# Performance work log

Measured on AMD Instinct MI355X. Metric: run time of the kernel, lower is better.

## Reference

```python
"""One layer of a hybrid autoregressive decoder trunk (Hymba-style parallel head groups).

Inputs:
  x          (BATCH, SEQ, D_MODEL) float32  residual stream
  p          (DEPTH, BATCH, SEQ, 256) float32 per-layer input embeddings
  positions  (BATCH, SEQ) int32 absolute token positions (used by rotary)
  plus all learned parameters (leading DEPTH axis).
Output: (BATCH, SEQ, D_MODEL).

Per layer (DeepNorm post-norm):
  h   = x @ W_in  -> [q | k | v | conv_a | conv_gate]
  att = sliding-window GQA (window 128, per-head sinks, partial rotary) on q,k,v
  cnv = Conformer conv group: GLU -> causal depthwise conv(31) -> LayerNorm -> swish
  x   = LN1(alpha * x + concat(att, cnv) @ W_out)
  r   = alpha * x + PEER(x)
  x   = LN2(r + sigmoid(r @ W_gate) * (p[i] @ W_ple))
"""
import jax, jax.numpy as jnp
from jax import lax

D_MODEL = 1024
BATCH = 16
SEQ = 2048
DEPTH = 1

N_Q_HEADS = 8
N_KV_HEADS = 2
HEAD_DIM = 64
ATTN_WIDTH = N_Q_HEADS * HEAD_DIM
KV_WIDTH = N_KV_HEADS * HEAD_DIM
WINDOW = 128
BLOCK = 128
ROPE_THETA = 500000.0
ROPE_DIM = HEAD_DIM // 4
CONV_WIDTH = D_MODEL - ATTN_WIDTH
CONV_WIDTH_K = 31
MIX_WIDTH = ATTN_WIDTH + CONV_WIDTH
IN_WIDTH = ATTN_WIDTH + 2 * KV_WIDTH + 2 * CONV_WIDTH
PEER_HEADS = 8
N_KEYS = 128
N_EXPERTS = N_KEYS * N_KEYS
PEER_QUERY_DIM = 256
PEER_HALF = PEER_QUERY_DIM // 2
PEER_TOPK = 16
PEER_CHUNK = 128
PLE_DIM = 256
DEEPNORM_ALPHA = (2 * DEPTH) ** 0.25
DEEPNORM_BETA = (8 * DEPTH) ** -0.25
LN_EPS = 1e-5
NEG_INF = -1e30


def layer_norm(x, g, b):
    xf = x.astype(jnp.float32)
    mu = jnp.mean(xf, axis=-1, keepdims=True)
    var = jnp.mean(jnp.square(xf - mu), axis=-1, keepdims=True)
    y = (xf - mu) * lax.rsqrt(var + LN_EPS) * g.astype(jnp.float32) + b.astype(jnp.float32)
    return y.astype(x.dtype)


def partial_rotary(t, positions):
    half = ROPE_DIM // 2
    inv_freq = ROPE_THETA ** (-jnp.arange(half, dtype=jnp.float32) * (2.0 / ROPE_DIM))
    ang = positions.astype(jnp.float32)[..., None] * inv_freq
    cos = jnp.cos(ang)[:, :, None, :]
    sin = jnp.sin(ang)[:, :, None, :]
    tr = t[..., :ROPE_DIM].astype(jnp.float32)
    t1, t2 = tr[..., :half], tr[..., half:]
    rot = jnp.concatenate([t1 * cos - t2 * sin, t2 * cos + t1 * sin], axis=-1).astype(t.dtype)
    return jnp.concatenate([rot, t[..., ROPE_DIM:]], axis=-1)


def sliding_window_attention(q, k, v, sinks):
    b, s = q.shape[0], q.shape[1]
    nb = s // BLOCK
    g = N_Q_HEADS // N_KV_HEADS
    qb = q.reshape(b, nb, BLOCK, N_KV_HEADS, g, HEAD_DIM)

    def band(t):
        tp = jnp.pad(t, ((0, 0), (BLOCK, 0), (0, 0), (0, 0)))
        tp = tp.reshape(b, nb + 1, BLOCK, N_KV_HEADS, HEAD_DIM)
        return jnp.concatenate([tp[:, :-1], tp[:, 1:]], axis=2)

    kb, vb = band(k), band(v)
    scores = jnp.einsum('bnqkgd,bnskd->bnkgqs', qb, kb).astype(jnp.float32) * (HEAD_DIM ** -0.5)
    qi = jnp.arange(BLOCK)[:, None]
    si = jnp.arange(2 * BLOCK)[None, :]
    diff = qi + BLOCK - si
    blk = jnp.arange(nb)[:, None, None]
    valid = (diff >= 0) & (diff < WINDOW) & (blk * BLOCK - BLOCK + si[None] >= 0)
    scores = jnp.where(valid[None, :, None, None], scores, NEG_INF)
    sink = sinks.astype(jnp.float32).reshape(1, 1, N_KV_HEADS, g, 1, 1)
    m = jnp.maximum(jnp.max(scores, axis=-1, keepdims=True), sink)
    e = jnp.exp(scores - m)
    denom = jnp.sum(e, axis=-1, keepdims=True) + jnp.exp(sink - m)
    probs = (e / denom).astype(v.dtype)
    out = jnp.einsum('bnkgqs,bnskd->bnqkgd', probs, vb)
    return out.reshape(b, s, ATTN_WIDTH)


def conv_group(a, gate, conv_w, conv_b, ln_g, ln_b):
    h = a * jax.nn.sigmoid(gate)
    h = lax.conv_general_dilated(
        h, conv_w[:, None, :].astype(h.dtype), window_strides=(1,),
        padding=((CONV_WIDTH_K - 1, 0),),
        dimension_numbers=('NWC', 'WIO', 'NWC'),
        feature_group_count=CONV_WIDTH) + conv_b
    h = layer_norm(h, ln_g, ln_b)
    return jax.nn.silu(h)


def peer(x, w_query, sub_keys, u_table, v_table):
    b, s, d = x.shape
    t = b * s
    xt = x.reshape(t, d)
    q = (xt @ w_query).reshape(t, PEER_HEADS, 2, PEER_HALF)
    sc = jnp.einsum('thpc,hpnc->thpn', q, sub_keys).astype(jnp.float32)
    top_s, top_i = lax.top_k(sc, PEER_TOPK)
    cand = top_s[:, :, 0, :, None] + top_s[:, :, 1, None, :]
    best_s, best_c = lax.top_k(cand.reshape(t, PEER_HEADS, PEER_TOPK * PEER_TOPK), PEER_TOPK)
    i1 = jnp.take_along_axis(top_i[:, :, 0], best_c // PEER_TOPK, axis=-1)
    i2 = jnp.take_along_axis(top_i[:, :, 1], best_c % PEER_TOPK, axis=-1)
    n_chunks = t // PEER_CHUNK
    ids = (i1 * N_KEYS + i2).reshape(n_chunks, PEER_CHUNK, PEER_HEADS * PEER_TOPK)
    gates = jax.nn.softmax(best_s, axis=-1).astype(x.dtype).reshape(n_chunks, PEER_CHUNK, PEER_HEADS * PEER_TOPK)
    xc = xt.reshape(n_chunks, PEER_CHUNK, d)

    def chunk(args):
        xk, idk, gk = args
        u = jnp.take(u_table, idk, axis=0)
        h = jnp.einsum('cd,ced->ce', xk, u)
        act = jax.nn.gelu(h, approximate=False) * gk
        return jnp.einsum('ce,ced->cd', act, jnp.take(v_table, idk, axis=0))

    out = lax.map(chunk, (xc, ids, gates))
    return out.reshape(b, s, d)


def setup_inputs(seed: int = 0) -> dict:
    key = jax.random.key(seed)
    ks = jax.random.split(key, 24)
    f32 = jnp.float32
    nrm = lambda k, shape, scale: jax.random.normal(k, shape, f32) * scale
    x = jax.random.normal(ks[0], (BATCH, SEQ, D_MODEL), f32)
    p = jax.random.normal(ks[1], (DEPTH, BATCH, SEQ, PLE_DIM), f32)
    offsets = jax.random.randint(ks[2], (BATCH,), 0, 1024, dtype=jnp.int32)
    positions = (offsets[:, None] + jnp.arange(SEQ, dtype=jnp.int32)[None, :]).astype(jnp.int32)
    return {
        "x": x,
        "p": p,
        "positions": positions,
        "w_in": nrm(ks[3], (DEPTH, D_MODEL, IN_WIDTH), D_MODEL ** -0.5),
        "sinks": nrm(ks[4], (DEPTH, N_Q_HEADS), 0.5),
        "conv_w": nrm(ks[5], (DEPTH, CONV_WIDTH_K, CONV_WIDTH), CONV_WIDTH_K ** -0.5),
        "conv_b": nrm(ks[6], (DEPTH, CONV_WIDTH), 0.01),
        "conv_ln_g": 1.0 + nrm(ks[7], (DEPTH, CONV_WIDTH), 0.02),
        "conv_ln_b": nrm(ks[8], (DEPTH, CONV_WIDTH), 0.01),
        "w_out": nrm(ks[9], (DEPTH, MIX_WIDTH, D_MODEL), DEEPNORM_BETA * MIX_WIDTH ** -0.5),
        "ln1_g": 1.0 + nrm(ks[10], (DEPTH, D_MODEL), 0.02),
        "ln1_b": nrm(ks[11], (DEPTH, D_MODEL), 0.01),
        "peer_query": nrm(ks[12], (DEPTH, D_MODEL, PEER_HEADS * PEER_QUERY_DIM), D_MODEL ** -0.5),
        "peer_keys": nrm(ks[13], (DEPTH, PEER_HEADS, 2, N_KEYS, PEER_HALF), PEER_HALF ** -0.5),
        "peer_u": nrm(ks[14], (DEPTH, N_EXPERTS, D_MODEL), D_MODEL ** -0.5),
        "peer_v": nrm(ks[15], (DEPTH, N_EXPERTS, D_MODEL), DEEPNORM_BETA * PEER_HEADS ** -0.5),
        "ple_proj": nrm(ks[16], (DEPTH, PLE_DIM, D_MODEL), DEEPNORM_BETA * PLE_DIM ** -0.5),
        "ple_gate": nrm(ks[17], (DEPTH, D_MODEL, D_MODEL), D_MODEL ** -0.5),
        "ln2_g": 1.0 + nrm(ks[18], (DEPTH, D_MODEL), 0.02),
        "ln2_b": nrm(ks[19], (DEPTH, D_MODEL), 0.01),
    }


def reference(x, p, positions, w_in, sinks, conv_w, conv_b, conv_ln_g, conv_ln_b, w_out,
              ln1_g, ln1_b, peer_query, peer_keys, peer_u, peer_v, ple_proj, ple_gate,
              ln2_g, ln2_b):
    b, s, _ = x.shape
    splits = [ATTN_WIDTH, ATTN_WIDTH + KV_WIDTH, ATTN_WIDTH + 2 * KV_WIDTH,
              ATTN_WIDTH + 2 * KV_WIDTH + CONV_WIDTH]
    for i in range(DEPTH):
        h = x @ w_in[i]
        q, k, v, ca, cg = jnp.split(h, splits, axis=-1)
        q = partial_rotary(q.reshape(b, s, N_Q_HEADS, HEAD_DIM), positions)
        k = partial_rotary(k.reshape(b, s, N_KV_HEADS, HEAD_DIM), positions)
        v = v.reshape(b, s, N_KV_HEADS, HEAD_DIM)
        attn = sliding_window_attention(q, k, v, sinks[i])
        conv = conv_group(ca, cg, conv_w[i], conv_b[i], conv_ln_g[i], conv_ln_b[i])
        mixed = jnp.concatenate([attn, conv], axis=-1) @ w_out[i]
        x = layer_norm(DEEPNORM_ALPHA * x + mixed, ln1_g[i], ln1_b[i])
        r = DEEPNORM_ALPHA * x + peer(x, peer_query[i], peer_keys[i], peer_u[i], peer_v[i])
        e = jax.nn.sigmoid(r @ ple_gate[i]) * (p[i] @ ple_proj[i])
        x = layer_norm(r + e, ln2_g[i], ln2_b[i])
    return x
```

## Files before the change

### kernel.hip

```cpp
#include <hip/hip_runtime.h>
#include <stdint.h>
#include <cstdio>

typedef unsigned short bf16_t;
typedef short bf16x8 __attribute__((ext_vector_type(8)));
typedef float f32x4 __attribute__((ext_vector_type(4)));
typedef unsigned u32x4 __attribute__((ext_vector_type(4)));
typedef float f32x2 __attribute__((ext_vector_type(2)));
typedef long i64;

#define T_TOK 32768
#define SEQ 2048
#define DM 1024
#define INW 1792
#define ALPHA 1.189207115002721f
#define LN_EPS 1e-5f

__device__ __forceinline__ bf16_t f2bf(float f) {
    unsigned u = __float_as_uint(f);
    u += 0x7fffu + ((u >> 16) & 1u);
    return (bf16_t)(u >> 16);
}
__device__ __forceinline__ float bf2f(bf16_t b) { return __uint_as_float(((unsigned)b) << 16); }
__device__ __forceinline__ float bflo(unsigned w) { return __uint_as_float(w << 16); }
// ... 70 lines not shown
        *(u32x4*)(Wt + (size_t)nd * K + k0 + kc + 8) = o1;
    }
}
__device__ void cvt_wq_fold(const Params& p, unsigned char* smem) {
    for (int i = blockIdx.x * 256 + threadIdx.x; i < DM * 256; i += gridDim.x * 256) {
        const int d = i >> 8, c8 = (i & 255) * 8;
        const float gd = p.ln1_g[d];
        const f32x4 a = *(const f32x4*)(p.wq + (size_t)d * 2048 + c8), b = *(const f32x4*)(p.wq + (size_t)d * 2048 + c8 + 4);
        u32x4 o; o[0] = pack2(a[0] * gd, a[1] * gd); o[1] = pack2(a[2] * gd, a[3] * gd); o[2] = pack2(b[0] * gd, b[1] * gd); o[3] = pack2(b[2] * gd, b[3] * gd);
        *(u32x4*)(p.Wqb + (size_t)d * 2048 + c8) = o;
    }
    float* red = (float*)smem;
    const int lane = threadIdx.x & 63, wid = threadIdx.x >> 6;
    for (int cb = blockIdx.x; cb < 512; cb += gridDim.x) {
        f32x4 sg = {0.f, 0.f, 0.f, 0.f}, sb = {0.f, 0.f, 0.f, 0.f};
#pragma unroll
        for (int q = 0; q < 4; ++q) {
            const int d = threadIdx.x * 4 + q;
            const f32x4 v = *(const f32x4*)(p.wq + (size_t)d * 2048 + cb * 4);
            sg += v * p.ln1_g[d]; sb += v * p.ln1_b[d];
        }
        __syncthreads();
#pragma unroll
        for (int q = 0; q < 4; ++q) {
            const float a = wave_sum(sg[q]), b = wave_sum(sb[q]);
            if (lane == 0) { red[wid * 8 + q] = a; red[wid * 8 + 4 + q] = b; }
        }
        __syncthreads();
        if (threadIdx.x < 8) {
            const float t = (red[threadIdx.x] + red[8 + threadIdx.x]) + (red[16 + threadIdx.x] + red[24 + threadIdx.x]);
            p.wgb[(threadIdx.x >> 2) * 2048 + cb * 4 + (threadIdx.x & 3)] = t;
        }
    }
}
template <bool FOLD>
__device__ void cvt_table_fp8(const Params& p, const float* __restrict__ src, unsigned char* __restrict__ dst, bf16_t* __restrict__ scl, int rows) {
    const int lane = threadIdx.x & 63, wid = threadIdx.x >> 6;
    const int nw = gridDim.x * 4;
    for (int r0 = blockIdx.x * 4 + wid; r0 < rows; r0 += 4 * nw) {
        f32x4 v[4][4];
#pragma unroll
        for (int q = 0; q < 4; ++q) {
            const int r = (r0 + q * nw < rows) ? r0 + q * nw : r0;
            const float* sr = src + (size_t)r * DM + lane * 16;
#pragma unroll
            for (int k = 0; k < 4; ++k) v[q][k] = *(const f32x4*)(sr + 4 * k);
        }
        f32x4 gv[4], bv[4];
        if (FOLD) {
#pragma unroll
            for (int k = 0; k < 4; ++k) { gv[k] = *(const f32x4*)(p.ln1_g + lane * 16 + 4 * k); bv[k] = *(const f32x4*)(p.ln1_b + lane * 16 + 4 * k); }
        }
#pragma unroll
        for (int q = 0; q < 4; ++q) {
            const int r = r0 + q * nw;
            if (FOLD) {
                float cu = 0.f, bu = 0.f;
#pragma unroll
                for (int k = 0; k < 4; ++k) { bu += (bv[k][0] * v[q][k][0] + bv[k][1] * v[q][k][1]) + (bv[k][2] * v[q][k][2] + bv[k][3] * v[q][k][3]); v[q][k] = v[q][k] * gv[k]; cu += (v[q][k][0] + v[q][k][1]) + (v[q][k][2] + v[q][k][3]); }
                cu = wave_sum(cu); bu = wave_sum(bu);
                if (lane == 0 && r < rows) p.cb2[r] = pack2(cu, bu);
            }
            float m = 0.f;
#pragma unroll
            for (int k = 0; k < 4; ++k)
#pragma unroll
                for (int i = 0; i < 4; ++i) m = fmaxf(m, fabsf(v[q][k][i]));
#pragma unroll
            for (int o = 32; o >= 1; o >>= 1) m = fmaxf(m, __shfl_xor(m, o));
            int ex = (m > 0.f) ? (8 - (int)((__float_as_uint(m) >> 23) & 0xffu) + 127 - ((__float_as_uint(m) & 0x7fffffu) > 0x600000u ? 1 : 0)) : 0;
            ex = min(max(ex, -100), 100);
            const float sc = __uint_as_float((unsigned)(127 + ex) << 23);
            u32x4 w;
#pragma unroll
            for (int k = 0; k < 4; ++k)
                w[k] = __builtin_amdgcn_cvt_pk_fp8_f32(v[q][k][2] * sc, v[q][k][3] * sc, __builtin_amdgcn_cvt_pk_fp8_f32(v[q][k][0] * sc, v[q][k][1] * sc, 0, false), true);
            if (r < rows) {
                *(u32x4*)(dst + (size_t)(lane >> 3) * (16384 * 128) + (size_t)r * 128 + (lane & 7) * 16) = w;
                if (lane == 0) scl[2 * r] = (bf16_t)(((unsigned)(127 - ex) << 23) >> 16);
            }
        }
    }
}
__device__ void ph_prep(const Params& p, unsigned char* smem) {
    float* tile = (float*)smem;
    cvt_rows(p.x, p.xb, (size_t)T_TOK * DM);
    cvt_rows(p.p, p.pb, (size_t)T_TOK * 256);
    cvt_table_fp8<true>(p, p.pu, p.u8, p.sc2, 16384);
    cvt_table_fp8<false>(p, p.pv, p.v8, p.sc2 + 1, 16384);
    cvt_rows(p.keys, p.keysb, (size_t)16 * 128 * 128);
    for (int i = blockIdx.x * 256 + threadIdx.x; i < T_TOK * 8; i += gridDim.x * 256) {
        const int t = i >> 3, j = i & 7;
        const float inv = powf(500000.0f, -(float)j * 0.125f);
        float sn, cs; sincosf((float)p.pos[t] * inv, &sn, &cs);
        p.rope[t * 16 + j] = cs; p.rope[t * 16 + 8 + j] = sn;
    }
    transpose_cvt<true>(p.w_in, p.WinT, DM, INW, tile);
    transpose_cvt(p.w_out, p.WoutT, DM, DM, tile);
    cvt_wq_fold(p, smem);
    transpose_cvt(p.ple_gate, p.WgT, DM, DM, tile);
    transpose_cvt(p.ple_proj, p.WpT, 256, DM, tile);
}

#define LDS_AS __attribute__((address_space(3)))
#define GEMM_STAGE 32768
template <bool PRE = false, bool NEXT = false>
__device__ __forceinline__ void gemm128(const bf16_t* __restrict__ A, int lda, const bf16_t* __restrict__ Bt, int ldb, int K,
                                        unsigned char* smem, f32x4 (&acc)[4][4],
                                        const bf16_t* __restrict__ nA = nullptr, int nlda = 0, const bf16_t* __restrict__ nB = nullptr, int nldb = 0) {
    LDS_AS unsigned char* lds = (LDS_AS unsigned char*)smem;
    const int tid = threadIdx.x, lane = tid & 63, wid = __builtin_amdgcn_readfirstlane(tid >> 6);
    const int wr = wid >> 1, wc = wid & 1, fr = lane & 15, fq = lane >> 4;
    const int nk = K / 64;
    const int prow = lane >> 3, pc = (lane & 7) ^ prow;
    const bf16_t* gA = A + (size_t)(wid * 32 + prow) * lda + pc * 8;
    const bf16_t* gB = Bt + (size_t)(wid * 32 + prow) * ldb + pc * 8;
    const size_t a8 = (size_t)8 * lda, b8 = (size_t)8 * ldb;
#define GEMM_ISSUE(kt, st) do { \
        _Pragma("unroll") for (int _i = 0; _i < 4; ++_i) { \
            __builtin_amdgcn_global_load_lds((const unsigned*)(gA + _i * a8 + (size_t)(kt) * 64), (LDS_AS unsigned*)(lds + (st) * GEMM_STAGE + (wid * 4 + _i) * 1024), 16, 0, 0); \
            __builtin_amdgcn_global_load_lds((const unsigned*)(gB + _i * b8 + (size_t)(kt) * 64), (LDS_AS unsigned*)(lds + (st) * GEMM_STAGE + 16384 + (wid * 4 + _i) * 1024), 16, 0, 0); \
        } } while (0)
    const int swz0 = ((0 * 4 + fq) ^ (fr & 7)) * 16, swz1 = ((1 * 4 + fq) ^ (fr & 7)) * 16;
    const int aoff = (wr * 64 + fr) * 128, boff = 16384 + (wc * 64 + fr) * 128;
    if (!PRE) GEMM_ISSUE(0, 0);
#pragma unroll 1
    for (int kt = 0; kt < nk; ++kt) {
        const int st = kt & 1;
        asm volatile("s_waitcnt vmcnt(0)" ::: "memory");
        __builtin_amdgcn_s_barrier();
        asm volatile("" ::: "memory");
        if (kt + 1 < nk) GEMM_ISSUE(kt + 1, st ^ 1);
        else if (NEXT) {
            const bf16_t* qA = nA + (size_t)(wid * 32 + prow) * nlda + pc * 8;
            const bf16_t* qB = nB + (size_t)(wid * 32 + prow) * nldb + pc * 8;
#pragma unroll
            for (int _i = 0; _i < 4; ++_i) {
                __builtin_amdgcn_global_load_lds((const unsigned*)(qA + (size_t)(_i * 8) * nlda), (LDS_AS unsigned*)(lds + (wid * 4 + _i) * 1024), 16, 0, 0);
                __builtin_amdgcn_global_load_lds((const unsigned*)(qB + (size_t)(_i * 8) * nldb), (LDS_AS unsigned*)(lds + 16384 + (wid * 4 + _i) * 1024), 16, 0, 0);
            }
        }
        const LDS_AS unsigned char* sb = lds + st * GEMM_STAGE;
        bf16x8 af0[4], bf0[4], af1[4], bf1[4];
#pragma unroll
        for (int mi = 0; mi < 4; ++mi) af0[mi] = *(const LDS_AS bf16x8*)(sb + aoff + mi * 2048 + swz0);
#pragma unroll
        for (int ni = 0; ni < 4; ++ni) bf0[ni] = *(const LDS_AS bf16x8*)(sb + boff + ni * 2048 + swz0);
#pragma unroll
        for (int mi = 0; mi < 4; ++mi) af1[mi] = *(const LDS_AS bf16x8*)(sb + aoff + mi * 2048 + swz1);
#pragma unroll
        for (int ni = 0; ni < 4; ++ni) bf1[ni] = *(const LDS_AS bf16x8*)(sb + boff + ni * 2048 + swz1);
#pragma unroll
        for (int mi = 0; mi < 4; ++mi)
#pragma unroll
            for (int ni = 0; ni < 4; ++ni)
                acc[mi][ni] = __builtin_amdgcn_mfma_f32_16x16x32_bf16(bf0[ni], af0[mi], acc[mi][ni], 0, 0, 0);
#pragma unroll
        for (int mi = 0; mi < 4; ++mi)
#pragma unroll
            for (int ni = 0; ni < 4; ++ni)
                acc[mi][ni] = __builtin_amdgcn_mfma_f32_16x16x32_bf16(bf1[ni], af1[mi], acc[mi][ni], 0, 0, 0);
        __builtin_amdgcn_sched_group_barrier(0x100, 8, 0);
#pragma unroll
        for (int q = 0; q < 8; ++q) { __builtin_amdgcn_sched_group_barrier(0x008, 2, 0); __builtin_amdgcn_sched_group_barrier(0x100, 1, 0); }
        __builtin_amdgcn_sched_group_barrier(0x008, 16, 0);
        asm volatile("s_waitcnt lgkmcnt(0)" ::: "memory");
        __builtin_amdgcn_s_barrier();
        asm volatile("" ::: "memory");
    }
#undef GEMM_ISSUE
}
#define GW_STAGE 24576
__device__ __forceinline__ void gemmW(const bf16_t* __restrict__ A, int lda, const bf16_t* __restrict__ Bt, int ldb, int K,
                                      unsigned char* smem, f32x4 (&acc)[4][8]) {
    LDS_AS unsigned char* lds = (LDS_AS unsigned char*)smem;
    const int tid = threadIdx.x, lane = tid & 63, wid = __builtin_amdgcn_readfirstlane(tid >> 6);
    const int wr = wid >> 1, wc = wid & 1, fr = lane & 15, fq = lane >> 4;
    const int nk = K / 32;
    const int prow = lane >> 2, pc = (lane & 3) ^ ((4 - ((prow >> 2) & 3)) & 3);
    const bf16_t* gA = A + (size_t)(wid * 32 + prow) * lda + pc * 8;
    const bf16_t* gB = Bt + (size_t)(wid * 64 + prow) * ldb + pc * 8;
    const size_t a16 = (size_t)16 * lda, b16 = (size_t)16 * ldb;
#define GW_ISSUE(kt, st) do { \
        _Pragma("unroll") for (int _i = 0; _i < 2; ++_i) \
            __builtin_amdgcn_global_load_lds((const unsigned*)(gA + _i * a16 + (size_t)(kt) * 32), (LDS_AS unsigned*)(lds + (st) * GW_STAGE + (wid * 2 + _i) * 1024), 16, 0, 0); \
        _Pragma("unroll") for (int _i = 0; _i < 4; ++_i) \
            __builtin_amdgcn_global_load_lds((const unsigned*)(gB + _i * b16 + (size_t)(kt) * 32), (LDS_AS unsigned*)(lds + (st) * GW_STAGE + 8192 + (wid * 4 + _i) * 1024), 16, 0, 0); \
        } while (0)
    const int swz = (fq ^ ((4 - ((fr >> 2) & 3)) & 3)) * 16;
    const int aoff = (wr * 64 + fr) * 64 + swz, boff = 8192 + (wc * 128 + fr) * 64 + swz;
    GW_ISSUE(0, 0);
#pragma unroll 1
    for (int kt = 0; kt < nk; ++kt) {
        const int st = kt & 1;
        asm volatile("s_waitcnt vmcnt(0)" ::: "memory");
        __builtin_amdgcn_s_barrier();
        asm volatile("" ::: "memory");
        if (kt + 1 < nk) GW_ISSUE(kt + 1, st ^ 1);
        const LDS_AS unsigned char* sb = lds + st * GW_STAGE;
        bf16x8 af[4], bfr[8];
#pragma unroll
        for (int mi = 0; mi < 4; ++mi) af[mi] = *(const LDS_AS bf16x8*)(sb + aoff + mi * 1024);
#pragma unroll
        for (int ni = 0; ni < 8; ++ni) bfr[ni] = *(const LDS_AS bf16x8*)(sb + boff + ni * 1024);
#pragma unroll
        for (int ni = 0; ni < 8; ++ni)
#pragma unroll
            for (int mi = 0; mi < 4; ++mi)
                acc[mi][ni] = __builtin_amdgcn_mfma_f32_16x16x32_bf16(bfr[ni], af[mi], acc[mi][ni], 0, 0, 0);
        asm volatile("s_waitcnt lgkmcnt(0)" ::: "memory");
        __builtin_amdgcn_s_barrier();
        asm volatile("" ::: "memory");
    }
#undef GW_ISSUE
}
__device__ __forceinline__ void zero_accw(f32x4 (&acc)[4][8]) {
#pragma unroll
    for (int a = 0; a < 4; ++a)
#pragma unroll
        for (int b = 0; b < 8; ++b) acc[a][b] = (f32x4){0.f, 0.f, 0.f, 0.f};
}
__device__ __forceinline__ void zero_acc(f32x4 (&acc)[4][4]) {
#pragma unroll
    for (int a = 0; a < 4; ++a)
#pragma unroll
        for (int b = 0; b < 4; ++b) acc[a][b] = (f32x4){0.f, 0.f, 0.f, 0.f};
}
#define GEMM_SMEM (2 * GEMM_STAGE)

__device__ void ph_gemm_in(const Params& p, unsigned char* smem, const int vb) {
    const int ntn = INW / 128;
    const int tid = threadIdx.x, lane = tid & 63, wid = tid >> 6, wr = wid >> 1, wc = wid & 1, fr = lane & 15, fq = lane >> 4;
    const int ntiles = (T_TOK / 128) * ntn;
    bool pre = false;
    for (int t = vb; t < ntiles; t += gridDim.x) {
        const int m0 = (t / ntn) * 128, n0 = (t % ntn) * 128;
        const int tn = t + gridDim.x;
        const bool has_next = tn < ntiles;
        const bf16_t* nA = p.xb + (size_t)((has_next ? tn : t) / ntn) * 128 * DM;
        const bf16_t* nB = p.WinT + (size_t)((has_next ? tn : t) % ntn) * 128 * DM;
        f32x4 acc[4][4]; zero_acc(acc);
        if (pre) { if (has_next) gemm128<true, true>(p.xb + (size_t)m0 * DM, DM, p.WinT + (size_t)n0 * DM, DM, DM, smem, acc, nA, DM, nB, DM);
                   else          gemm128<true, false>(p.xb + (size_t)m0 * DM, DM, p.WinT + (size_t)n0 * DM, DM, DM, smem, acc); }
        else     { if (has_next) gemm128<false, true>(p.xb + (size_t)m0 * DM, DM, p.WinT + (size_t)n0 * DM, DM, DM, smem, acc, nA, DM, nB, DM);
                   else          gemm128<false, false>(p.xb + (size_t)m0 * DM, DM, p.WinT + (size_t)n0 * DM, DM, DM, smem, acc); }
        pre = has_next;
        if (n0 >= 768) {
            const int cb = ((n0 - 768) >> 7) * 64 + wc * 32 + fq * 4;
#pragma unroll
            for (int mi = 0; mi < 4; ++mi) {
                const int row = m0 + wr * 64 + mi * 16 + fr;
#pragma unroll
                for (int k2 = 0; k2 < 2; ++k2) {
                    const f32x4 a = acc[mi][2 * k2], gt = acc[mi][2 * k2 + 1];
                    uint2 o; o.x = pack2(sigmul(a[0], gt[0]), sigmul(a[1], gt[1])); o.y = pack2(sigmul(a[2], gt[2]), sigmul(a[3], gt[3]));
                    *(uint2*)(p.hb + (size_t)row * INW + 768 + cb + k2 * 16) = o;
                }
            }
        } else {
#pragma unroll
        for (int mi = 0; mi < 4; ++mi) {
            const int row = m0 + wr * 64 + mi * 16 + fr;
#pragma unroll
            for (int ni = 0; ni < 4; ++ni) {
                const int col0 = n0 + wc * 64 + ni * 16;
                f32x4 v = acc[mi][ni];
                if (col0 < 640 && (col0 & 63) == 0) {
                    const f32x4 cs = *(const f32x4*)(p.rope + (size_t)row * 16 + (fq & 1) * 4), sn = *(const f32x4*)(p.rope + (size_t)row * 16 + 8 + (fq & 1) * 4);
#pragma unroll
                    for (int r = 0; r < 4; ++r) {
                        const float other = __shfl_xor(v[r], 32);
                        v[r] = (fq < 2) ? (v[r] * cs[r] - other * sn[r]) : (v[r] * cs[r] + other * sn[r]);
                    }
                }
                uint2 o; o.x = pack2(v[0], v[1]); o.y = pack2(v[2], v[3]);
                *(uint2*)(p.hb + (size_t)row * INW + col0 + fq * 4) = o;
            }
        }
        }
    }
}

#define ASTR 72
#define VSTR 260
typedef float f32x16 __attribute__((ext_vector_type(16)));
typedef unsigned u32x2 __attribute__((ext_vector_type(2)));
__device__ void ph_attn(const Params& p, unsigned char* smem, const int vb) {
    bf16_t* sK = (bf16_t*)smem;
    bf16_t* sVt = sK + 256 * ASTR;
    const int tid = threadIdx.x, lane = tid & 63, wid = tid >> 6, r32 = lane & 31, hh = lane >> 5;
    const float C1 = 0.125f * 1.4426950408889634f, LOG2E = 1.4426950408889634f;
    for (int u = vb; u < 16 * 16 * 2; u += gridDim.x) {
        const int kvh = u & 1, nb = (u >> 1) & 15, b = u >> 5;
        __syncthreads();
        for (int c = tid; c < 256 * 8; c += 256) {
            const int li = c >> 3, kc = c & 7;
            const int pos = nb * 128 - 128 + li;
            u32x4 kv = {0u, 0u, 0u, 0u}, vv = {0u, 0u, 0u, 0u};
            if (pos >= 0) {
                const bf16_t* base = p.hb + (size_t)(b * SEQ + pos) * INW;
                kv = *(const u32x4*)(base + 512 + kvh * 64 + kc * 8);
                vv = *(const u32x4*)(base + 640 + kvh * 64 + kc * 8);
            }
            *(u32x4*)(sK + li * ASTR + kc * 8) = kv;
#pragma unroll
            for (int i = 0; i < 4; ++i) {
                sVt[(kc * 8 + 2 * i) * VSTR + li] = (bf16_t)(vv[i] & 0xffffu);
                sVt[(kc * 8 + 2 * i + 1) * VSTR + li] = (bf16_t)(vv[i] >> 16);
            }
        }
        __syncthreads();
        const int hq = kvh * 4 + wid;
        const float sink2 = p.sinks[hq] * LOG2E;
        bf16x8 qn[4];
        {
            const size_t tr0 = (size_t)(b * SEQ + nb * 128 + r32);
#pragma unroll
            for (int ks = 0; ks < 4; ++ks) qn[ks] = *(const bf16x8*)(p.hb + tr0 * INW + hq * 64 + ks * 16 + hh * 8);
        }
#pragma unroll 1
        for (int qt = 0; qt < 4; ++qt) {
            const size_t trow = (size_t)(b * SEQ + nb * 128 + qt * 32 + r32);
            bf16x8 qf[4];
#pragma unroll
            for (int ks = 0; ks < 4; ++ks) qf[ks] = qn[ks];
            {
                const size_t trn = (size_t)(b * SEQ + nb * 128 + (qt < 3 ? qt + 1 : qt) * 32 + r32);
#pragma unroll
                for (int ks = 0; ks < 4; ++ks) qn[ks] = *(const bf16x8*)(p.hb + trn * INW + hq * 64 + ks * 16 + hh * 8);
            }
            f32x16 S[5];
#pragma unroll
            for (int j = 0; j < 5; ++j) {
#pragma unroll
                for (int r = 0; r < 16; ++r) S[j][r] = 0.f;
#pragma unroll
                for (int ks = 0; ks < 4; ++ks) {
                    const bf16x8 a = *(const bf16x8*)(sK + ((qt + j) * 32 + r32) * ASTR + ks * 16 + hh * 8);
                    S[j] = __builtin_amdgcn_mfma_f32_32x32x16_bf16(a, qf[ks], S[j], 0, 0, 0);
                }
            }
            float m2 = sink2;
#pragma unroll
            for (int j = 0; j < 5; ++j) {
                const bool tile_ok = (nb > 0) || (qt + j >= 4);
#pragma unroll
                for (int r = 0; r < 16; ++r) {
                    const int kl = (r & 3) + 8 * (r >> 2) + 4 * hh;
                    bool ok = tile_ok;
                    if (j == 0) ok = ok && (kl > r32);
                    if (j == 4) ok = ok && (kl <= r32);
                    const float t = ok ? S[j][r] * C1 : -1.0e30f;
                    S[j][r] = t;
                    m2 = fmaxf(m2, t);
                }
            }
            m2 = fmaxf(m2, __shfl_xor(m2, 32));
            float l = 0.f;
#pragma unroll
            for (int j = 0; j < 5; ++j)
#pragma unroll
                for (int r = 0; r < 16; ++r) { const float e = __builtin_amdgcn_exp2f(S[j][r] - m2); S[j][r] = e; l += e; }
            l += __shfl_xor(l, 32);
// ... 582 lines not shown
#pragma unroll
        for (int ct = 0; ct < 8; ++ct) acc[ct] = (f32x4){0.f, 0.f, 0.f, 0.f};
        asm volatile("s_waitcnt vmcnt(8)" ::: "memory");
#pragma unroll
        for (int ks = 0; ks < 2; ++ks)
#pragma unroll
            for (int ct = 0; ct < 8; ++ct) {
                const v2i32 bv = __builtin_amdgcn_ds_read_tr8_b64_v2i32((LDS_AS v2i32*)(tb + ks * 4096 + ((ct ^ key) << 4)));
                acc[ct] = __builtin_amdgcn_mfma_f32_16x16x32_fp8_fp8(xa[ks], (i64)(((unsigned long long)(unsigned)bv[1] << 32) | (unsigned)bv[0]), acc[ct], 0, 0, 0);
            }
        {
            unsigned idv[16]; PV_IDS(n + 1, idv);
            PV_RING(n + 2);
#pragma unroll
            for (int i = 0; i < 8; ++i) PV_DMA(i, idv[i]);
            asm volatile("s_waitcnt vmcnt(9)" ::: "memory");
#pragma unroll
            for (int ks = 2; ks < 4; ++ks)
#pragma unroll
                for (int ct = 0; ct < 8; ++ct) {
                    const v2i32 bv = __builtin_amdgcn_ds_read_tr8_b64_v2i32((LDS_AS v2i32*)(tb + ks * 4096 + ((ct ^ key) << 4)));
                    acc[ct] = __builtin_amdgcn_mfma_f32_16x16x32_fp8_fp8(xa[ks], (i64)(((unsigned long long)(unsigned)bv[1] << 32) | (unsigned)bv[0]), acc[ct], 0, 0, 0);
                }
#pragma unroll
            for (int i = 8; i < 16; ++i) PV_DMA(i, idv[i]);
        }
        float va, vc;
        {
            const float w0 = acc[0][0] + acc[0][1], w1 = acc[1][0] + acc[1][1], w2 = acc[2][0] + acc[2][1], w3 = acc[3][0] + acc[3][1];
            const float w4 = acc[4][0] + acc[4][1], w5 = acc[5][0] + acc[5][1], w6 = acc[6][0] + acc[6][1], w7 = acc[7][0] + acc[7][1];
            va = kb == 0 ? w0 : (kb == 1 ? w2 : (kb == 2 ? w4 : w6));
            vc = kb == 0 ? w1 : (kb == 1 ? w3 : (kb == 2 ? w5 : w7));
        }
        const bool od = (j & 1) != 0;
        const float got = __shfl_xor(od ? va : vc, 1);
        const float p0 = (od ? got : va) * isc, p1 = (od ? vc : got) * isc;
        const float r0 = ALPHA * ((bflo(yw) - mu) * rs * g2.x + b2.x) + p0, r1 = ALPHA * ((bfhi(yw) - mu) * rs * g2.y + b2.y) + p1;
        *(unsigned*)(p.rb + (size_t)t * DM + d0) = pack2(r0, r1);
    }
    asm volatile("s_waitcnt vmcnt(0)" ::: "memory");
}

__device__ void ph_gemm_ple(const Params& p, unsigned char* smem, const int vb) {
    const int ntn = DM / 128;
    const int tid = threadIdx.x, lane = tid & 63, wid = tid >> 6, wr = wid >> 1, wc = wid & 1, fr = lane & 15, fq = lane >> 4;
    const int ntiles = (T_TOK / 128) * ntn;
    bool pre = false;
    for (int t = vb; t < ntiles; t += gridDim.x) {
        const int m0 = (t / ntn) * 128, n0 = (t % ntn) * 128;
        const int tn = t + gridDim.x;
        const bool has_next = tn < ntiles;
        const bf16_t* nA = p.pb + (size_t)((has_next ? tn : t) / ntn) * 128 * 256;
        const bf16_t* nB = p.WpT + (size_t)((has_next ? tn : t) % ntn) * 128 * 256;
        const bf16_t* gA = p.rb + (size_t)m0 * DM; const bf16_t* gB = p.WgT + (size_t)n0 * DM;
        f32x4 acc[4][4], acc2[4][4]; zero_acc(acc); zero_acc(acc2);
        if (pre) gemm128<true, true>(p.pb + (size_t)m0 * 256, 256, p.WpT + (size_t)n0 * 256, 256, 256, smem, acc2, gA, DM, gB, DM);
        else     gemm128<false, true>(p.pb + (size_t)m0 * 256, 256, p.WpT + (size_t)n0 * 256, 256, 256, smem, acc2, gA, DM, gB, DM);
        if (has_next) gemm128<true, true>(gA, DM, gB, DM, DM, smem, acc, nA, 256, nB, 256);
        else          gemm128<true, false>(gA, DM, gB, DM, DM, smem, acc);
        pre = has_next;
#pragma unroll
        for (int mi = 0; mi < 4; ++mi) {
            const int row = m0 + wr * 64 + mi * 16 + fr;
#pragma unroll
            for (int ni = 0; ni < 4; ++ni) {
                const int col = n0 + wc * 64 + ni * 16 + fq * 4;
                const u32x2 rw = *(const u32x2*)(p.rb + (size_t)row * DM + col);
                f32x4 rv = {bflo(rw[0]), bfhi(rw[0]), bflo(rw[1]), bfhi(rw[1])};
#pragma unroll
                for (int r = 0; r < 4; ++r) rv[r] += sigmul(acc2[mi][ni][r], acc[mi][ni][r]);
                *(f32x4*)(p.out + (size_t)row * DM + col) = rv;
            }
        }
    }
}

#define XB_TMO      128
#define XB_XCNT(j)  (256  + 64 * (j))
#define XB_XSUB(j)  (1280 + 64 * (j))
#define XB_XGEN(j)  (2304 + 64 * (j))
#define XB_TOP      3328
#define XB_TOPGEN   3392
#define XCD_BAR_WORDS 3456
#define XB_SPIN_CAP (1u << 20)
__device__ __forceinline__ unsigned xb_ld(unsigned* p)              { return __hip_atomic_load(p, __ATOMIC_RELAXED, __HIP_MEMORY_SCOPE_AGENT); }
__device__ __forceinline__ unsigned xb_add(unsigned* p, unsigned v) { return __hip_atomic_fetch_add(p, v, __ATOMIC_RELAXED, __HIP_MEMORY_SCOPE_AGENT); }
__device__ __forceinline__ unsigned xb_xcc_id() { return (unsigned)__builtin_amdgcn_s_getreg((3 << 11) | 20) & 0xFu; }
#define XB_SPIN(cond, bar) do { unsigned _sp = 0; while (cond) { __builtin_amdgcn_s_sleep(1); \
    if ((++_sp & 255u) == 0u) { if (xb_ld(&(bar)[XB_TMO])) break; if (_sp > XB_SPIN_CAP) { atomicAdd(&(bar)[XB_TMO], 1u); break; } } } } while (0)
struct XcdBarrier { unsigned* bar; unsigned x; volatile LDS_AS unsigned* st; };
__device__ __forceinline__ XcdBarrier xcd_barrier_post(unsigned* bar, volatile LDS_AS unsigned* st) {
    XcdBarrier b; b.bar = bar; b.x = xb_xcc_id(); b.st = st;
    if (threadIdx.x == 0) st[3] = xb_add(&bar[XB_XCNT(b.x)], 1u);
    return b;
}
__device__ __forceinline__ void xcd_barrier_complete(unsigned* bar, unsigned x, unsigned rank, unsigned& nloc, unsigned& nx, unsigned& vb) {
    const unsigned G = gridDim.x;
    unsigned sum, cnt, mine, sp = 0u; bool even;
    for (;;) {
        sum = 0u; cnt = 0u; mine = 0u; even = true;
#pragma unroll
        for (unsigned j = 0; j < 16; ++j) {
            const unsigned c = xb_ld(&bar[XB_XCNT(j)]); sum += c; cnt += (c > 0u) ? 1u : 0u; mine = (j == x) ? c : mine;
            even = even && (c == ((j < 8u) ? (G >> 3) : 0u));
        }
        if (sum == G) break;
        __builtin_amdgcn_s_sleep(1);
        if ((++sp & 255u) == 0u) { if (xb_ld(&bar[XB_TMO])) break; if (sp > XB_SPIN_CAP) { atomicAdd(&bar[XB_TMO], 1u); break; } }
    }
    nloc = mine > 0u ? mine : 1u; nx = cnt > 0u ? cnt : 1u;
    vb = (even && sum == G && (G & 7u) == 0u) ? (x * (G >> 3) + rank) : blockIdx.x;
}
__device__ __forceinline__ void xcd_barrier(const XcdBarrier& b) {
    asm volatile("s_waitcnt vmcnt(0)" ::: "memory");
    __syncthreads();
    if (threadIdx.x == 0) {
        unsigned* bar = b.bar;
        __builtin_amdgcn_s_waitcnt(0);
        unsigned nloc = b.st[0], nx = b.st[1];
        if (nloc == 0u) { unsigned vb; xcd_barrier_complete(bar, b.x, b.st[3], nloc, nx, vb); b.st[0] = nloc; b.st[1] = nx; b.st[2] = vb; }
        const unsigned old = xb_add(&bar[XB_XSUB(b.x)], 1u);
        const unsigned gen = old / nloc;
        if (old + 1u == (gen + 1u) * nloc) {
            __builtin_amdgcn_fence(__ATOMIC_RELEASE, "agent");
            asm volatile("s_waitcnt vmcnt(0)" ::: "memory");
            const unsigned og = xb_add(&bar[XB_TOP], 1u);
            const unsigned tg = og / nx;
            if (og + 1u == (tg + 1u) * nx) xb_add(&bar[XB_TOPGEN], 1u);
            else XB_SPIN(xb_ld(&bar[XB_TOPGEN]) == tg, bar);
            __builtin_amdgcn_fence(__ATOMIC_ACQUIRE, "agent");
            xb_add(&bar[XB_XGEN(b.x)], 1u);
            asm volatile("s_waitcnt vmcnt(0)" ::: "memory");
        } else {
            XB_SPIN(xb_ld(&bar[XB_XGEN(b.x)]) == gen, bar);
            __builtin_amdgcn_fence(__ATOMIC_ACQUIRE, "agent");
            asm volatile("s_waitcnt vmcnt(0)" ::: "memory");
        }
    }
    __syncthreads();
}

#define SMEM_PHASE (256 * ASTR * 2 * 2)
#define SMEM_BYTES (SMEM_PHASE + 16)
__global__ void __launch_bounds__(256, 2) mega(Params p) {
    __shared__ __attribute__((aligned(16))) unsigned char smem[SMEM_BYTES];
    volatile LDS_AS unsigned* st = (volatile LDS_AS unsigned*)(LDS_AS unsigned char*)(smem + SMEM_PHASE);
    if (threadIdx.x < 4) st[threadIdx.x] = 0u;
    __syncthreads();
    const XcdBarrier gb = xcd_barrier_post(p.bar, st);
    ph_prep(p, smem);            xcd_barrier(gb);
    const int vb = (int)st[2];
    ph_gemm_in(p, smem, vb);     xcd_barrier(gb);
    ph_attn(p, smem, vb);
    ph_conv(p, smem, vb);        xcd_barrier(gb);
    ph_mprep(p, smem, vb);
    ph_gemm_out(p, smem, vb);    xcd_barrier(gb);
    ph_route(p, smem, vb);       xcd_barrier(gb);
    ph_peer_u(p, smem, vb);      xcd_barrier(gb);
    ph_peer_act(p, smem, vb);    xcd_barrier(gb);
    ph_peer_v(p, smem, vb);      xcd_barrier(gb);
    ph_gemm_ple(p, smem, vb);    xcd_barrier(gb);
    ph_ln2(p, vb);
}

extern "C" void kernel_launch(void* const* d_in, const int* in_sizes, int n_in, void* d_out, int out_size, void* d_ws, size_t ws_size,
                              hipStream_t stream) {
    Params p{};
    p.x = (const float*)d_in[0]; p.p = (const float*)d_in[1]; p.pos = (const int*)d_in[2];
    p.w_in = (const float*)d_in[3]; p.sinks = (const float*)d_in[4]; p.conv_w = (const float*)d_in[5]; p.conv_b = (const float*)d_in[6];
    p.cln_g = (const float*)d_in[7]; p.cln_b = (const float*)d_in[8]; p.w_out = (const float*)d_in[9]; p.ln1_g = (const float*)d_in[10];
    p.ln1_b = (const float*)d_in[11]; p.wq = (const float*)d_in[12]; p.keys = (const float*)d_in[13]; p.pu = (const float*)d_in[14];
    p.pv = (const float*)d_in[15]; p.ple_proj = (const float*)d_in[16]; p.ple_gate = (const float*)d_in[17]; p.ln2_g = (const float*)d_in[18];
    p.ln2_b = (const float*)d_in[19];
    p.out = (float*)d_out;
    unsigned char* ws = (unsigned char*)d_ws;
    const size_t MiB = 1024 * 1024;
    p.y1 = (float*)(ws + 0 * MiB);
    p.hb = (bf16_t*)(ws + 128 * MiB);
    p.hp = (bf16_t*)(ws + 128 * MiB);
    p.xb = (bf16_t*)(ws + 256 * MiB);
    p.mixb = (bf16_t*)(ws + 320 * MiB);
    p.rb = (bf16_t*)(ws + 320 * MiB);
    p.pb = (bf16_t*)(ws + 384 * MiB);
    p.u8 = (unsigned char*)(ws + 400 * MiB);
    p.v8 = (unsigned char*)(ws + 416 * MiB);
    p.sc2 = (bf16_t*)(ws + 432 * MiB);
    p.rope = (float*)(ws + 434 * MiB);
    p.stats = (float*)(ws + 436 * MiB);
    p.cb2 = (unsigned*)(ws + 438 * MiB);
    p.mext = (bf16_t*)(ws + 440 * MiB);
    p.yext = (bf16_t*)(ws + 442 * MiB);
    p.y1b = (bf16_t*)(ws + 0 * MiB);
    p.ids = (int*)(ws + 464 * MiB);
    p.gates = (float*)(ws + 480 * MiB);
    unsigned char* wb = ws + 496 * MiB;
    p.WinT = (bf16_t*)wb; wb += (size_t)INW * DM * 2;
    p.WoutT = (bf16_t*)wb; wb += (size_t)DM * DM * 2;
    p.WgT = (bf16_t*)wb; wb += (size_t)DM * DM * 2;
    p.WpT = (bf16_t*)wb; wb += (size_t)DM * 256 * 2;
    p.keysb = (bf16_t*)wb; wb += (size_t)16 * 128 * 128 * 2;
    p.Wqb = (bf16_t*)(ws + 240 * MiB);
    p.MT = (bf16_t*)(ws + 244 * MiB);
    p.bar = (unsigned*)(ws + 510 * MiB);
    p.wgb = (float*)(p.bar + XCD_BAR_WORDS + 640);

    static int grid_blocks = 0;
    if (!grid_blocks) {
        int dev = 0, cus = 0, per_cu = 0;
        (void)hipGetDevice(&dev);
        (void)hipDeviceGetAttribute(&cus, hipDeviceAttributeMultiprocessorCount, dev);
        (void)hipOccupancyMaxActiveBlocksPerMultiprocessor(&per_cu, mega, 256, 0);
        if (per_cu > 2) per_cu = 2;
        grid_blocks = cus * per_cu;
    }
    (void)hipMemsetAsync(p.bar, 0, (XCD_BAR_WORDS + 640 + 4096) * sizeof(unsigned), stream);
    void* args[] = {&p};
    hipError_t e = hipLaunchCooperativeKernel((void*)mega, dim3(grid_blocks), dim3(256), args, 0, stream);
    if (e != hipSuccess) fprintf(stderr, "cooperative launch failed: %s (grid %d)\n", hipGetErrorString(e), grid_blocks);
}
```

Baseline: 1.359 ms.

## Overlap secondary weight prep with input GEMM using CU-paired block ranks

Splits the prep phase so only x conversion, rope tables and W_in transpose come before the first grid barrier. The remaining conversions (PEER tables, W_out, W_q fold, PLE weights) move into the input-GEMM phase: one block of each CU pair does them before its GEMM tiles and the other after. A new per-CU hardware-ID counter gives virtual block indices that put the two blocks of each CU on adjacent ranks, so the prep work and the GEMM work share each CU. This removes a barrier's worth of serial prep time, but adds setup logic and some imbalance within the GEMM phase.

```diff
diff --git a/kernel.hip b/kernel.hip
--- a/kernel.hip
+++ b/kernel.hip
@@ -176,13 +176,22 @@
         }
     }
 }
-__device__ void ph_prep(const Params& p, unsigned char* smem) {
+__device__ void ph_prep_b(const Params& p, unsigned char* smem) {
     float* tile = (float*)smem;
-    cvt_rows(p.x, p.xb, (size_t)T_TOK * DM);
+    __syncthreads();
     cvt_rows(p.p, p.pb, (size_t)T_TOK * 256);
     cvt_table_fp8<true>(p, p.pu, p.u8, p.sc2, 16384);
     cvt_table_fp8<false>(p, p.pv, p.v8, p.sc2 + 1, 16384);
     cvt_rows(p.keys, p.keysb, (size_t)16 * 128 * 128);
+    transpose_cvt(p.w_out, p.WoutT, DM, DM, tile);
+    cvt_wq_fold(p, smem);
+    transpose_cvt(p.ple_gate, p.WgT, DM, DM, tile);
+    transpose_cvt(p.ple_proj, p.WpT, 256, DM, tile);
+    __syncthreads();
+}
+__device__ void ph_prep(const Params& p, unsigned char* smem) {
+    float* tile = (float*)smem;
+    cvt_rows(p.x, p.xb, (size_t)T_TOK * DM);
     for (int i = blockIdx.x * 256 + threadIdx.x; i < T_TOK * 8; i += gridDim.x * 256) {
         const int t = i >> 3, j = i & 7;
         const float inv = powf(500000.0f, -(float)j * 0.125f);
@@ -190,10 +199,6 @@
         p.rope[t * 16 + j] = cs; p.rope[t * 16 + 8 + j] = sn;
     }
     transpose_cvt<true>(p.w_in, p.WinT, DM, INW, tile);
-    transpose_cvt(p.w_out, p.WoutT, DM, DM, tile);
-    cvt_wq_fold(p, smem);
-    transpose_cvt(p.ple_gate, p.WgT, DM, DM, tile);
-    transpose_cvt(p.ple_proj, p.WpT, 256, DM, tile);
 }
 
 #define LDS_AS __attribute__((address_space(3)))
@@ -326,6 +331,8 @@
     const int ntn = INW / 128;
     const int tid = threadIdx.x, lane = tid & 63, wid = tid >> 6, wr = wid >> 1, wc = wid & 1, fr = lane & 15, fq = lane >> 4;
     const int ntiles = (T_TOK / 128) * ntn;
+    if ((vb & 1) == 0) ph_prep_b(p, smem);
+    {
     bool pre = false;
     for (int t = vb; t < ntiles; t += gridDim.x) {
         const int m0 = (t / ntn) * 128, n0 = (t % ntn) * 128;
@@ -373,6 +380,8 @@
         }
         }
     }
+    }
+    if ((vb & 1) != 0) ph_prep_b(p, smem);
 }
 
 #define ASTR 72
@@ -1121,6 +1130,7 @@
 #define XB_TOP      3328
 #define XB_TOPGEN   3392
 #define XCD_BAR_WORDS 3456
+#define XB_CUCNT    (XCD_BAR_WORDS + 640 + 4096)
 #define XB_SPIN_CAP (1u << 20)
 __device__ __forceinline__ unsigned xb_ld(unsigned* p)              { return __hip_atomic_load(p, __ATOMIC_RELAXED, __HIP_MEMORY_SCOPE_AGENT); }
 __device__ __forceinline__ unsigned xb_add(unsigned* p, unsigned v) { return __hip_atomic_fetch_add(p, v, __ATOMIC_RELAXED, __HIP_MEMORY_SCOPE_AGENT); }
@@ -1130,10 +1140,16 @@
 struct XcdBarrier { unsigned* bar; unsigned x; volatile LDS_AS unsigned* st; };
 __device__ __forceinline__ XcdBarrier xcd_barrier_post(unsigned* bar, volatile LDS_AS unsigned* st) {
     XcdBarrier b; b.bar = bar; b.x = xb_xcc_id(); b.st = st;
-    if (threadIdx.x == 0) st[3] = xb_add(&bar[XB_XCNT(b.x)], 1u);
+    if (threadIdx.x == 0) {
+        const unsigned key = ((unsigned)__builtin_amdgcn_s_getreg((7 << 11) | (8 << 6) | 4)) & 0xffu;
+        st[4] = key;
+        st[5] = xb_add(&bar[XB_CUCNT + b.x * 256u + key], 1u);
+        asm volatile("s_waitcnt vmcnt(0)" ::: "memory");
+        st[3] = xb_add(&bar[XB_XCNT(b.x)], 1u);
+    }
     return b;
 }
-__device__ __forceinline__ void xcd_barrier_complete(unsigned* bar, unsigned x, unsigned rank, unsigned& nloc, unsigned& nx, unsigned& vb) {
+__device__ __forceinline__ void xcd_barrier_complete(unsigned* bar, unsigned x, unsigned rank, unsigned& nloc, unsigned& nx, unsigned& vb, unsigned& ev) {
     const unsigned G = gridDim.x;
     unsigned sum, cnt, mine, sp = 0u; bool even;
     for (;;) {
@@ -1148,7 +1164,8 @@
         if ((++sp & 255u) == 0u) { if (xb_ld(&bar[XB_TMO])) break; if (sp > XB_SPIN_CAP) { atomicAdd(&bar[XB_TMO], 1u); break; } }
     }
     nloc = mine > 0u ? mine : 1u; nx = cnt > 0u ? cnt : 1u;
-    vb = (even && sum == G && (G & 7u) == 0u) ? (x * (G >> 3) + rank) : blockIdx.x;
+    ev = (even && sum == G && (G & 7u) == 0u) ? 1u : 0u;
+    vb = ev ? (x * (G >> 3) + rank) : blockIdx.x;
 }
 __device__ __forceinline__ void xcd_barrier(const XcdBarrier& b) {
     asm volatile("s_waitcnt vmcnt(0)" ::: "memory");
@@ -1157,7 +1174,7 @@
         unsigned* bar = b.bar;
         __builtin_amdgcn_s_waitcnt(0);
         unsigned nloc = b.st[0], nx = b.st[1];
-        if (nloc == 0u) { unsigned vb; xcd_barrier_complete(bar, b.x, b.st[3], nloc, nx, vb); b.st[0] = nloc; b.st[1] = nx; b.st[2] = vb; }
+        if (nloc == 0u) { unsigned vb, ev; xcd_barrier_complete(bar, b.x, b.st[3], nloc, nx, vb, ev); b.st[0] = nloc; b.st[1] = nx; b.st[2] = vb; b.st[6] = ev; }
         const unsigned old = xb_add(&bar[XB_XSUB(b.x)], 1u);
         const unsigned gen = old / nloc;
         if (old + 1u == (gen + 1u) * nloc) {
@@ -1179,16 +1196,38 @@
     __syncthreads();
 }
 
+__device__ int cu_pair_vb(unsigned* bar, unsigned x, volatile LDS_AS unsigned* st, unsigned char* smem, int vb_old) {
+    const unsigned G = gridDim.x, wid = threadIdx.x >> 6;
+    const unsigned c = xb_ld(&bar[XB_CUCNT + x * 256u + threadIdx.x]);
+    const unsigned long long has = __ballot(c > 0u), bad = __ballot(c != 0u && c != 2u);
+    unsigned long long* m = (unsigned long long*)smem;
+    __syncthreads();
+    if ((threadIdx.x & 63) == 0) { m[wid] = has; m[4 + wid] = bad; }
+    __syncthreads();
+    const unsigned key = st[4], slot = st[5], ev = st[6];
+    unsigned rank = 0u, npop = 0u; bool anybad = false;
+#pragma unroll
+    for (unsigned w = 0; w < 4; ++w) {
+        const unsigned long long mk = m[w];
+        npop += (unsigned)__popcll(mk); anybad = anybad || (m[4 + w] != 0ull);
+        if (key >= w * 64u + 64u) rank += (unsigned)__popcll(mk);
+        else if (key >= w * 64u) rank += (unsigned)__popcll(mk & ((1ull << (key - w * 64u)) - 1ull));
+    }
+    __syncthreads();
+    const bool valid = ev != 0u && !anybad && npop * 2u == (G >> 3) && slot < 2u;
+    return valid ? (int)(x * (G >> 3) + 2u * rank + slot) : vb_old;
+}
+
 #define SMEM_PHASE (256 * ASTR * 2 * 2)
-#define SMEM_BYTES (SMEM_PHASE + 16)
+#define SMEM_BYTES (SMEM_PHASE + 32)
 __global__ void __launch_bounds__(256, 2) mega(Params p) {
     __shared__ __attribute__((aligned(16))) unsigned char smem[SMEM_BYTES];
     volatile LDS_AS unsigned* st = (volatile LDS_AS unsigned*)(LDS_AS unsigned char*)(smem + SMEM_PHASE);
-    if (threadIdx.x < 4) st[threadIdx.x] = 0u;
+    if (threadIdx.x < 8) st[threadIdx.x] = 0u;
     __syncthreads();
     const XcdBarrier gb = xcd_barrier_post(p.bar, st);
     ph_prep(p, smem);            xcd_barrier(gb);
-    const int vb = (int)st[2];
+    const int vb = cu_pair_vb(p.bar, gb.x, st, smem, (int)st[2]);
     ph_gemm_in(p, smem, vb);     xcd_barrier(gb);
     ph_attn(p, smem, vb);
     ph_conv(p, smem, vb);        xcd_barrier(gb);
@@ -1252,7 +1291,7 @@
         if (per_cu > 2) per_cu = 2;
         grid_blocks = cus * per_cu;
     }
-    (void)hipMemsetAsync(p.bar, 0, (XCD_BAR_WORDS + 640 + 4096) * sizeof(unsigned), stream);
+    (void)hipMemsetAsync(p.bar, 0, (XCD_BAR_WORDS + 640 + 4096 + 2048) * sizeof(unsigned), stream);
     void* args[] = {&p};
     hipError_t e = hipLaunchCooperativeKernel((void*)mega, dim3(grid_blocks), dim3(256), args, 0, stream);
     if (e != hipSuccess) fprintf(stderr, "cooperative launch failed: %s (grid %d)\n", hipGetErrorString(e), grid_blocks);
```

New measurement: 1.357 ms. No clear change (-0.1%).
